# Kernel optimization log

Measured on AMD Instinct MI355X. Metric: run time of the kernel, lower is better.

Reference implementation:

```python
"""Hybrid decoder block: parallel gated branches (Griffin-style merge) of a causal
multi-scale pooling mixer (PoolFormer style) and chunked gated linear attention (GLA),
with sandwich RMSNorm (Gemma-2 style) around both the mixing sub-layer and a SwiGLU FFN.

Input  x: (BATCH, SEQ, D_MODEL) float32
Output  : (BATCH, SEQ, D_MODEL) float32
"""
import jax, jax.numpy as jnp
from jax import lax
import numpy as np

D_MODEL = 2048
BATCH = 4
SEQ = 8192
DEPTH = 1

POOL_WINDOWS = (2, 4, 8, 16)
POOL_GROUPS = 4
POOL_WIDTH = D_MODEL // 2
POOL_GROUP_DIM = POOL_WIDTH // POOL_GROUPS
GLA_HEADS = 4
GLA_KEY_DIM = D_MODEL // 2
GLA_VALUE_DIM = D_MODEL
GLA_HEAD_K = GLA_KEY_DIM // GLA_HEADS
GLA_HEAD_V = GLA_VALUE_DIM // GLA_HEADS
GLA_GATE_RANK = 16
GLA_GATE_TAU = 16.0
GLA_CHUNK = 64
D_FF = -(-8 * D_MODEL // (3 * 256)) * 256
N_BRANCHES = 2
EPS = 1e-6
IN_SIZES = (POOL_WIDTH, GLA_KEY_DIM, GLA_KEY_DIM, GLA_VALUE_DIM, GLA_GATE_RANK, GLA_VALUE_DIM, N_BRANCHES * D_MODEL)
D_IN = sum(IN_SIZES)


def rms_norm(x, g):
    xf = x.astype(jnp.float32)
    y = xf * lax.rsqrt(jnp.mean(xf * xf, axis=-1, keepdims=True) + EPS)
    return (y * g.astype(jnp.float32)).astype(x.dtype)


def split_combined(z):
    idx = [int(i) for i in np.cumsum(IN_SIZES)[:-1]]
    return jnp.split(z, idx, axis=-1)


def pool_mixer(p, w_pool, pool_scale):
    """p: (B,T,POOL_WIDTH). Per group: trailing-window mean (window w) minus token,
    then per-group linear map and per-channel scale."""
    B, T, _ = p.shape
    pg = p.reshape(B, T, POOL_GROUPS, POOL_GROUP_DIM).astype(jnp.float32)
    cs = jnp.concatenate([jnp.zeros((B, 1, POOL_GROUPS, POOL_GROUP_DIM), jnp.float32),
                          jnp.cumsum(pg, axis=1)], axis=1)
    pos = jnp.arange(T)
    outs = []
    for g, w in enumerate(POOL_WINDOWS):
        c = cs[:, :, g]
        lo = jnp.maximum(pos + 1 - w, 0)
        win_sum = c[:, 1:] - jnp.take(c, lo, axis=1)
        count = (pos + 1 - lo).astype(jnp.float32)
        outs.append(win_sum / count[None, :, None] - pg[:, :, g])
    d = jnp.stack(outs, axis=2).astype(p.dtype)
    y = jnp.einsum('btgc,gcd->btgd', d, w_pool).reshape(B, T, POOL_WIDTH)
    return y * pool_scale


def gla_chunked(q, k, v, log_a):
    """q,k,log_a: (B,T,H,dk); v: (B,T,H,dv). Causal gated linear attention:
    S_t = diag(a_t) S_{t-1} + k_t^T v_t,  o_t = q_t S_t. Chunkwise form."""
    B, T, H, dk = q.shape
    dv = v.shape[-1]
    nC = T // GLA_CHUNK
    C = GLA_CHUNK

    def chunks(t):
        return t.astype(jnp.float32).reshape(B, nC, C, H, t.shape[-1]).transpose(1, 0, 3, 2, 4)

    qc = chunks(q) * (dk ** -0.5)
    kc, vc = chunks(k), chunks(v)
    Gc = jnp.cumsum(chunks(log_a), axis=3)
    mask = jnp.tril(jnp.ones((C, C), dtype=bool))

    def step(S, inp):
        qi, ki, vi, Gi = inp
        o_inter = jnp.einsum('bhik,bhkv->bhiv', qi * jnp.exp(Gi), S)
        diff = Gi[:, :, :, None, :] - Gi[:, :, None, :, :]
        decay = jnp.exp(jnp.where(mask[:, :, None], diff, -jnp.inf))
        A = jnp.einsum('bhik,bhjk,bhijk->bhij', qi, ki, decay)
        o_intra = jnp.einsum('bhij,bhjv->bhiv', A, vi)
        G_last = Gi[:, :, -1]
        k_dec = ki * jnp.exp(G_last[:, :, None] - Gi)
        S_new = jnp.exp(G_last)[..., None] * S + jnp.einsum('bhjk,bhjv->bhkv', k_dec, vi)
        return S_new, o_inter + o_intra

    S0 = jnp.zeros((B, H, dk, dv), jnp.float32)
    _, o = lax.scan(step, S0, (qc, kc, vc, Gc))
    return o.transpose(1, 0, 3, 2, 4).reshape(B, T, H, dv).astype(v.dtype)


def setup_inputs(seed: int = 0) -> dict:
    key = jax.random.key(seed)
    ks = jax.random.split(key, 20)
    f32 = jnp.float32
    L = DEPTH

    def nrm(k, shape, fan_in):
        return jax.random.normal(k, shape, f32) * (fan_in ** -0.5)

    def gain(k, shape):
        return 1.0 + 0.05 * jax.random.normal(k, shape, f32)

    return {
        "x": jax.random.normal(ks[0], (BATCH, SEQ, D_MODEL), f32),
        "norm_mix_pre": gain(ks[1], (L, D_MODEL)),
        "w_in": nrm(ks[2], (L, D_MODEL, D_IN), D_MODEL),
        "w_gate_up": nrm(ks[3], (L, GLA_GATE_RANK, GLA_KEY_DIM), GLA_GATE_RANK),
        "b_gate": 0.1 * jax.random.normal(ks[4], (L, GLA_KEY_DIM), f32),
        "w_pool": nrm(ks[5], (L, POOL_GROUPS, POOL_GROUP_DIM, POOL_GROUP_DIM), POOL_GROUP_DIM),
        "pool_scale": gain(ks[6], (L, POOL_WIDTH)),
        "gla_norm": gain(ks[7], (L, GLA_HEAD_V)),
        "w_branch_a": nrm(ks[8], (L, POOL_WIDTH, D_MODEL), POOL_WIDTH),
        "w_branch_b": nrm(ks[9], (L, GLA_VALUE_DIM, D_MODEL), GLA_VALUE_DIM),
        "b_branch_gates": 0.01 * jax.random.normal(ks[10], (L, N_BRANCHES, D_MODEL), f32),
        "w_out": nrm(ks[11], (L, D_MODEL, D_MODEL), D_MODEL),
        "norm_mix_post": gain(ks[12], (L, D_MODEL)),
        "norm_ffn_pre": gain(ks[13], (L, D_MODEL)),
        "w_ffn_gate": nrm(ks[14], (L, D_MODEL, D_FF), D_MODEL),
        "w_ffn_up": nrm(ks[15], (L, D_MODEL, D_FF), D_MODEL),
        "w_ffn_down": nrm(ks[16], (L, D_FF, D_MODEL), D_FF),
        "norm_ffn_post": gain(ks[17], (L, D_MODEL)),
    }


def reference(x, norm_mix_pre, w_in, w_gate_up, b_gate, w_pool, pool_scale, gla_norm,
              w_branch_a, w_branch_b, b_branch_gates, w_out, norm_mix_post,
              norm_ffn_pre, w_ffn_gate, w_ffn_up, w_ffn_down, norm_ffn_post):
    B, T, _ = x.shape
    for l in range(DEPTH):
        h = rms_norm(x, norm_mix_pre[l])
        z = h @ w_in[l]
        p, q, k, v, g_lr, r, gate_logits = split_combined(z)
        y_a = pool_mixer(p, w_pool[l], pool_scale[l]) @ w_branch_a[l]
        log_a = jax.nn.log_sigmoid((g_lr @ w_gate_up[l] + b_gate[l]).astype(jnp.float32)) / GLA_GATE_TAU
        o = gla_chunked(q.reshape(B, T, GLA_HEADS, GLA_HEAD_K),
                        k.reshape(B, T, GLA_HEADS, GLA_HEAD_K),
                        v.reshape(B, T, GLA_HEADS, GLA_HEAD_V),
                        log_a.reshape(B, T, GLA_HEADS, GLA_HEAD_K))
        o = rms_norm(o, gla_norm[l]).reshape(B, T, GLA_VALUE_DIM) * jax.nn.silu(r)
        y_b = o @ w_branch_b[l]
        gates = jax.nn.sigmoid(gate_logits.reshape(B, T, N_BRANCHES, D_MODEL) + b_branch_gates[l])
        mixed = (gates[:, :, 0] * y_a + gates[:, :, 1] * y_b) @ w_out[l]
        x = x + rms_norm(mixed, norm_mix_post[l])
        h = rms_norm(x, norm_ffn_pre[l])
        f = (jax.nn.silu(h @ w_ffn_gate[l]) * (h @ w_ffn_up[l])) @ w_ffn_down[l]
        x = x + rms_norm(f, norm_ffn_post[l])
    return x
```

## Files before the change

kernel.hip:

```cpp
#include <hip/hip_runtime.h>
#include <hip/hip_cooperative_groups.h>
#include <cstdio>
#include <cstdint>
namespace cg = cooperative_groups;

namespace pg8 {
#define PG8_LAS __attribute__((address_space(3)))
typedef unsigned short bf16_t;
typedef short bf16x8 __attribute__((ext_vector_type(8)));
typedef float f32x4 __attribute__((ext_vector_type(4)));
typedef unsigned u32x4 __attribute__((ext_vector_type(4)));
constexpr int BM = 256, BK = 64, HALF = 128, HTB = HALF * BK * 2  , STAGE_BYTES = 8 * HTB, NXCD = 8, WGM = 8;

__host__ __device__ __forceinline__ int lds_byte(int r, int c) { const int st = (r >> 4) * 2 + (c >> 5), rr = r & 15, cc = c & 31, ob = rr * 64 + cc * 2; return st * 1024 + (ob ^ (((ob >> 9) & 1) << 5)); }
__host__ __device__ __forceinline__ void stage_rc(int b, int& R, int& C) { const int st = b / 1024, sb = b % 1024, swz = sb ^ (((sb >> 9) & 1) << 5); R = (st >> 1) * 16 + swz / 64; C = (st & 1) * 32 + (swz % 64) / 2; }
__host__ __device__ __forceinline__ int perm32(int rho) { const int n = rho >> 4, i = rho & 15; return 8 * (i >> 2) + 4 * n + (i & 3); }

struct Unit { int pm, pn; };
struct Gemm { const bf16_t* A; const bf16_t* Bt; int lda, ldb, K; size_t apn; };
struct StaticOrder {
    int nM, nN, nwg, G, c;
    __host__ __device__ void init(int M, int N, int G_, int c_) { nM = M / BM; nN = N / BM; nwg = nM * nN; G = G_; c = c_; }
    __host__ __device__ bool next(int i, Unit& u) const {
        const long L = (long)i * G + c; if (L >= nwg) return false;
// ... 92 lines not shown
            PG8_BAR; PG8_WAIT_L(0); PG8_MMA(1, 0, At, B0); PG8_BAR; PG8_SCHED;
            PG8_STAGE(PG8_SB(1, 1), b3 + hstepB, voffB);
            PG8_WAIT_V(6); PG8_BAR; PG8_MMA(1, 1, At, B1); PG8_BAR;
            }
        }
        if constexpr (ALIGN_EPI) { if (wr == 0) PG8_BAR; }
        if constexpr (!Epi::AFTER_DRAIN) { E(acc, cur, wr, wc, fr, fq); S.done(cur); }
        if (!has_next) break;
#pragma unroll
        for (int a = 0; a < 2; ++a)
#pragma unroll
            for (int b = 0; b < 2; ++b)
#pragma unroll
                for (int m = 0; m < 4; ++m)
#pragma unroll
                    for (int n = 0; n < 2; ++n) acc[a][b][m][n] = (f32x4){0.f, 0.f, 0.f, 0.f};
        cur = nxt; cA = nA; cB = nB; ++ui;
        if constexpr (ALIGN_EPI) { if (wr == 1) PG8_BAR; }
    }
    PG8_WAIT_V(0);
    if constexpr (!ALIGN_EPI) { if (wr == 0) PG8_BAR; }
    PG8_BAR;
    if constexpr (Epi::AFTER_DRAIN) { E.fused(acc, cur, wr, wc, fr, fq, lds, wid, lane); S.done(cur); }
#undef PG8_SA
#undef PG8_SB
#undef PG8_STAGE
#undef PG8_LDA
#undef PG8_LDB
#undef PG8_MMA
#undef PG8_WAIT_V
#undef PG8_WAIT_L
#undef PG8_BAR
#undef PG8_SCHED
}
}


#define LAS __attribute__((address_space(3)))
typedef unsigned short bf16;
typedef unsigned v4u __attribute__((ext_vector_type(4)));
typedef unsigned v2u __attribute__((ext_vector_type(2)));
using pg8::f32x4; using pg8::bf16x8; using pg8::Unit;
#define LDS_WAIT() asm volatile("s_waitcnt lgkmcnt(0)" ::: "memory")
#define BAR_LDS() do { asm volatile("s_waitcnt lgkmcnt(0)" ::: "memory"); __builtin_amdgcn_s_barrier(); asm volatile("" ::: "memory"); } while (0)

constexpr int NB = 4, T = 8192, D = 2048, M = NB * T;
constexpr int PW = 1024, KD = 1024, VD = 2048, HK = 256, HV = 512, FF = 5632, DIN = 11280, NZ = 11264, NGU = 11264, NCH = 128;
constexpr float EPS = 1e-6f;
constexpr int LDS_BYTES = 147456;
constexpr size_t MiB = 1u << 20;
constexpr size_t WS_WIN = 0, WS_WGU = 44 * MiB, WS_WD = 88 * MiB, WS_WB = 110 * MiB, WS_WOUT = 118 * MiB, WS_WA = 126 * MiB, WS_WP = 130 * MiB,
                 WS_GLR = 131 * MiB, WS_XN = 133 * MiB, WS_Z = 261 * MiB;
constexpr size_t Z_P = WS_Z, Z_Q = Z_P + 64 * MiB, Z_K = Z_Q + 64 * MiB, Z_V = Z_K + 64 * MiB, Z_R = Z_V + 128 * MiB, Z_G = Z_R + 128 * MiB, WS_END = Z_G + 256 * MiB;
constexpr size_t WS_CTL = WS_END, CTL_BYTES = 4096, WS_NEED = WS_END + CTL_BYTES;
constexpr int LDS_CTL = 131072 + 1024;
constexpr size_t WS_KDT = WS_XN, WS_QP = WS_XN + 64 * MiB, WS_T = WS_XN, WS_MIX = Z_Q, WS_U = WS_XN, WS_H2 = Z_G, WS_F = WS_Z, WS_FO = WS_Z + 352 * MiB;
constexpr size_t DO_DIFF = 0, DO_AMAT = 64 * MiB, DO_AVEC = 80 * MiB, DO_O = 96 * MiB;

struct Args { const float* in[18]; float* out; unsigned char* ws; };

__device__ __forceinline__ float bflo(unsigned u) { return __uint_as_float(u << 16); }
__device__ __forceinline__ float bfhi(unsigned u) { return __uint_as_float(u & 0xffff0000u); }
typedef float f32x2_t __attribute__((ext_vector_type(2)));
typedef __bf16 bf16x2_t __attribute__((ext_vector_type(2)));
__device__ __forceinline__ unsigned pk_c(float lo, float hi) { f32x2_t v = {lo, hi}; bf16x2_t b = __builtin_convertvector(v, bf16x2_t); return __builtin_bit_cast(unsigned, b); }
__device__ __forceinline__ unsigned pk(float lo, float hi) { return pg8::cvt_pk_bf16(lo, hi); }
__device__ __forceinline__ float sigm(float x) { return 1.f / (1.f + __expf(-x)); }
__device__ __forceinline__ float silu(float x) { return x / (1.f + __expf(-x)); }
__device__ __forceinline__ float wave_sum(float v) {
#pragma unroll
    for (int o = 1; o < 64; o <<= 1) v += __shfl_xor(v, o);
    return v;
}
__device__ __forceinline__ void unpack8(const v4u u, float (&f)[8]) {
    f[0] = bflo(u.x); f[1] = bfhi(u.x); f[2] = bflo(u.y); f[3] = bfhi(u.y); f[4] = bflo(u.z); f[5] = bfhi(u.z); f[6] = bflo(u.w); f[7] = bfhi(u.w);
}
__device__ __forceinline__ v4u pack8(const float (&f)[8]) { v4u u; u.x = pk(f[0], f[1]); u.y = pk(f[2], f[3]); u.z = pk(f[4], f[5]); u.w = pk(f[6], f[7]); return u; }

enum { E_Z = 0, E_POOL = 1, E_YA = 2, E_YB = 3, E_PLAIN = 4, E_SWIGLU = 5 };
template <int MODE> struct Epi {
    static constexpr bool PERM = true, AFTER_DRAIN = false;
    bf16* O; int ldc;
    const bf16* Gt;
    const bf16* Tin;
    const float* vec;
    bf16 *zP, *zQ, *zK, *zV, *zR, *zG;
    __device__ __forceinline__ void operator()(const f32x4 (&acc)[2][2][4][2], const Unit& u, int wr, int wc, int fr, int fq) const {
        const int row0 = u.pm * 256 + wr * 64 + fr, lc = wc * 32 + 8 * fq;
        if constexpr (MODE == E_SWIGLU) {
#pragma unroll
            for (int ai = 0; ai < 2; ++ai)
#pragma unroll
                for (int m = 0; m < 4; ++m) {
                    const f32x4 g0 = acc[ai][0][m][0], g1 = acc[ai][0][m][1], u0 = acc[ai][1][m][0], u1 = acc[ai][1][m][1];
                    v4u w; w.x = pk(silu(g0[0]) * u0[0], silu(g0[1]) * u0[1]); w.y = pk(silu(g0[2]) * u0[2], silu(g0[3]) * u0[3]);
                    w.z = pk(silu(g1[0]) * u1[0], silu(g1[1]) * u1[1]); w.w = pk(silu(g1[2]) * u1[2], silu(g1[3]) * u1[3]);
                    *(v4u*)(O + (size_t)(row0 + ai * 128 + m * 16) * ldc + u.pn * 128 + lc) = w; }
        } else {
            bf16* base = O; int ld = ldc, ct = u.pn * 256, op = 0;
            if constexpr (MODE == E_Z) {
                const int pn = u.pn;
                if (pn < 4) { base = zP; ld = 1024; ct = pn * 256; }
                else if (pn < 8) { base = zQ; ld = 1024; ct = (pn - 4) * 256; op = 1; }
                else if (pn < 12) { base = zK; ld = 1024; ct = (pn - 8) * 256; }
                else if (pn < 20) { base = zV; ld = 2048; ct = (pn - 12) * 256; }
                else if (pn < 28) { base = zR; ld = 2048; ct = (pn - 20) * 256; op = 2; }
                else { base = zG; ld = 4096; ct = (pn - 28) * 256; op = 3; }
// ... 44 lines not shown
    LDS_WAIT(); asm volatile("" ::: "memory");
}

__device__ __forceinline__ void phase0(const Args& a, LAS unsigned char* lds, int tid, int lane, int wave, int G) {
    unsigned char* ws = a.ws;
    LAS float* scr = (LAS float*)(lds + wave * 16384);
    const int gw = blockIdx.x * 8 + wave, NGW = G * 8;
    constexpr int I_IN = 32 * 352, I_GU = 32 * 176, I_D = 88 * 64, I_SQ = 32 * 64, I_A = 16 * 64, I_P = 4 * 4 * 8;
    constexpr int NITEMS = I_IN + 2 * I_GU + I_D + 2 * I_SQ + I_A + I_P;
    for (int it = gw; it < NITEMS; it += NGW) {
        int r = it;
        if (r < I_IN) { const int kb = r / 352, nb = r % 352, nd0 = 32 * nb, ns0 = nd0 < 5120 ? nd0 : nd0 + 16;
            transpose_item(a.in[2], DIN, D, 64 * kb, ns0, (bf16*)(ws + WS_WIN), nd0, scr, lane); continue; } r -= I_IN;
        if (r < I_GU) { const int kb = r / 176, nb = r % 176, c = 32 * nb, nd0 = (c >> 7) * 256 + (c & 127);
            transpose_item(a.in[14], FF, D, 64 * kb, c, (bf16*)(ws + WS_WGU), nd0, scr, lane); continue; } r -= I_GU;
        if (r < I_GU) { const int kb = r / 176, nb = r % 176, c = 32 * nb, nd0 = (c >> 7) * 256 + (c & 127) + 128;
            transpose_item(a.in[15], FF, D, 64 * kb, c, (bf16*)(ws + WS_WGU), nd0, scr, lane); continue; } r -= I_GU;
        if (r < I_D) { const int kb = r / 64, nb = r % 64;
            transpose_item(a.in[16], D, FF, 64 * kb, 32 * nb, (bf16*)(ws + WS_WD), 32 * nb, scr, lane); continue; } r -= I_D;
        if (r < I_SQ) { const int kb = r / 64, nb = r % 64;
            transpose_item(a.in[9], D, D, 64 * kb, 32 * nb, (bf16*)(ws + WS_WB), 32 * nb, scr, lane); continue; } r -= I_SQ;
        if (r < I_SQ) { const int kb = r / 64, nb = r % 64;
            transpose_item(a.in[11], D, D, 64 * kb, 32 * nb, (bf16*)(ws + WS_WOUT), 32 * nb, scr, lane); continue; } r -= I_SQ;
        if (r < I_A) { const int kb = r / 64, nb = r % 64;
            transpose_item(a.in[8], D, PW, 64 * kb, 32 * nb, (bf16*)(ws + WS_WA), 32 * nb, scr, lane); continue; } r -= I_A;
        { const int g = r / 32, rr = r % 32, kb = rr / 8, nb = rr % 8;
            transpose_item(a.in[5] + (size_t)g * 65536, 256, 256, 64 * kb, 32 * nb, (bf16*)(ws + WS_WP) + (size_t)g * 65536, 32 * nb, scr, lane); }
    }
    __syncthreads();
    LAS float* wgt = (LAS float*)lds;
    for (int e = tid; e < 2048 * 4; e += 512) { const int k = e >> 2, q4 = e & 3; const f32x4 v = *(const f32x4*)(a.in[2] + (size_t)k * DIN + 5120 + 4 * q4);
        wgt[(4 * q4 + 0) * 2048 + k] = v[0]; wgt[(4 * q4 + 1) * 2048 + k] = v[1]; wgt[(4 * q4 + 2) * 2048 + k] = v[2]; wgt[(4 * q4 + 3) * 2048 + k] = v[3]; }
    __syncthreads();
    f32x4 gn[8];
#pragma unroll
    for (int j = 0; j < 8; ++j) gn[j] = *(const f32x4*)(a.in[1] + 256 * j + 4 * lane);
    bf16* XN = (bf16*)(ws + WS_XN); float* glr = (float*)(ws + WS_GLR);
    typedef float f32x2 __attribute__((ext_vector_type(2)));
    f32x4 na[8], nb[8];
    if (gw < M / 2) {
#pragma unroll
        for (int j = 0; j < 8; ++j) { na[j] = *(const f32x4*)(a.in[0] + (size_t)(2 * gw) * D + 256 * j + 4 * lane); nb[j] = *(const f32x4*)(a.in[0] + (size_t)(2 * gw + 1) * D + 256 * j + 4 * lane); }
    }
    const int hi = lane >> 5;
    for (int pr = gw; pr < M / 2; pr += NGW) {
        const size_t ra = 2 * (size_t)pr, rb = ra + 1;
        f32x2 xab[8][4]; float ssa = 0.f, ssb = 0.f;
#pragma unroll
        for (int j = 0; j < 8; ++j) {
            const f32x4 va = na[j], vb = nb[j];
            ssa += (va[0] * va[0] + va[1] * va[1]) + (va[2] * va[2] + va[3] * va[3]); ssb += (vb[0] * vb[0] + vb[1] * vb[1]) + (vb[2] * vb[2] + vb[3] * vb[3]);
#pragma unroll
            for (int i = 0; i < 4; ++i) xab[j][i] = (f32x2){va[i] * gn[j][i], vb[i] * gn[j][i]}; }
        { const int nx = pr + NGW;
          if (nx < M / 2) {
#pragma unroll
              for (int j = 0; j < 8; ++j) { na[j] = *(const f32x4*)(a.in[0] + (size_t)(2 * nx) * D + 256 * j + 4 * lane); nb[j] = *(const f32x4*)(a.in[0] + (size_t)(2 * nx + 1) * D + 256 * j + 4 * lane); } } }
        const float rsa = rsqrtf(wave_sum(ssa) * (1.f / D) + EPS), rsb = rsqrtf(wave_sum(ssb) * (1.f / D) + EPS);
#pragma unroll
        for (int j = 0; j < 8; ++j) { v2u wa, wb; wa.x = pk(xab[j][0].x * rsa, xab[j][1].x * rsa); wa.y = pk(xab[j][2].x * rsa, xab[j][3].x * rsa); wb.x = pk(xab[j][0].y * rsb, xab[j][1].y * rsb); wb.y = pk(xab[j][2].y * rsb, xab[j][3].y * rsb);
            *(v2u*)(XN + ra * D + 256 * j + 4 * lane) = wa; *(v2u*)(XN + rb * D + 256 * j + 4 * lane) = wb; }
        float v[16];
#pragma unroll
        for (int jj = 0; jj < 16; ++jj) { f32x2 s0 = {0.f, 0.f}, s1 = {0.f, 0.f};
#pragma unroll
            for (int j = 0; j < 8; ++j) { const f32x4 w = *(const LAS f32x4*)(wgt + jj * 2048 + 256 * j + 4 * lane);
                s0 = xab[j][0] * w[0] + s0; s1 = xab[j][1] * w[1] + s1; s0 = xab[j][2] * w[2] + s0; s1 = xab[j][3] * w[3] + s1; }
            s0 = s0 + s1;
            const float mine = hi ? s0.y : s0.x, send = hi ? s0.x : s0.y;
            v[jj] = mine + __shfl_xor(send, 32); }
#pragma unroll
        for (int st = 0; st < 4; ++st) { const int n = 8 >> st, msk = 16 >> st; const bool b = (lane & msk) != 0;
#pragma unroll
            for (int i = 0; i < n; ++i) { const float mine = b ? v[i + n] : v[i], send = b ? v[i] : v[i + n]; v[i] = mine + __shfl_xor(send, msk); } }
        v[0] += __shfl_xor(v[0], 1);
        if ((lane & 1) == 0) glr[(ra + hi) * 16 + ((lane >> 1) & 15)] = v[0] * (hi ? rsb : rsa);
    }
}

template <int W> __device__ __forceinline__ void pool_block(const bf16* P, bf16* Dd, int tblk, int c8) {
    const int t0 = tblk * 8, pos0 = t0 & (T - 1);
    constexpr int R = W + 7;
    v4u rows[R];
#pragma unroll
    for (int r = 0; r < R; ++r) { const int dt = r - (W - 1); const bool valid = (pos0 + dt) >= 0;
        rows[r] = valid ? *(const v4u*)(P + (size_t)(t0 + dt) * 1024 + c8 * 8) : (v4u){0u, 0u, 0u, 0u}; }
    float s[8];
#pragma unroll
    for (int i = 0; i < 8; ++i) s[i] = 0.f;
#pragma unroll
    for (int r = 0; r < W - 1; ++r) { float f[8]; unpack8(rows[r], f);
#pragma unroll
        for (int i = 0; i < 8; ++i) s[i] += f[i]; }
#pragma unroll
    for (int o = 0; o < 8; ++o) {
        float cur[8]; unpack8(rows[o + W - 1], cur);
#pragma unroll
        for (int i = 0; i < 8; ++i) s[i] += cur[i];
        const int cnt = (pos0 + o + 1 < W) ? pos0 + o + 1 : W; const float inv = 1.f / (float)cnt;
        float d[8];
#pragma unroll
        for (int i = 0; i < 8; ++i) d[i] = s[i] * inv - cur[i];
        *(v4u*)(Dd + (size_t)(t0 + o) * 1024 + c8 * 8) = pack8(d);
        float old[8]; unpack8(rows[o], old);
#pragma unroll
        for (int i = 0; i < 8; ++i) s[i] -= old[i];
    }
}
__device__ __forceinline__ void pool_diff(const bf16* P, bf16* Dd, int lane, int wave, int G) {
    const int gw = blockIdx.x * 8 + wave, NGW = G * 8;
// ... 95 lines not shown
#define GLA_LOAD(cc, S) do { \
        _Pragma("unroll") for (int r = 0; r < 4; ++r) { const int e = tid + 512 * r; rq##S[r] = *(const v4u*)(qbase + (size_t)((cc) * 64 + (e >> 5)) * 1024 + (e & 31) * 8); } \
        _Pragma("unroll") for (int r = 0; r < 4; ++r) rk##S[r] = *(const v4u*)(ktbase + (size_t)(cc) * 16384 + (size_t)(tid + 512 * r) * 8); \
        ra##S = *(const v4u*)(abase + (size_t)(cc) * 4096 + tid * 8); \
        rv##S = *(const v2u*)(vbase + (size_t)((cc) * 64 + (tid >> 3)) * 2048 + (tid & 7) * 4); \
        rav##S = *(const f32x4*)(avbase + (cc) * 256 + (tid & 63) * 4); } while (0)
#define GLA_STEP(c, S) do { \
            _Pragma("unroll") for (int r = 0; r < 4; ++r) { const int e = tid + 512 * r; *(LAS v4u*)(lds + QS + (e >> 5) * 528 + (e & 31) * 16) = rq##S[r]; *(LAS v4u*)(lds + KT + (e >> 3) * 144 + (e & 7) * 16) = rk##S[r]; } \
            *(LAS v4u*)(lds + AS + (tid >> 3) * 144 + (tid & 7) * 16) = ra##S; \
            { LAS unsigned short* vt = (LAS unsigned short*)(lds + VT); const int j = tid >> 3, n0 = 4 * (tid & 7); \
              vt[(n0 + 0) * 72 + j] = (unsigned short)(rv##S.x & 0xffffu); vt[(n0 + 1) * 72 + j] = (unsigned short)(rv##S.x >> 16); \
              vt[(n0 + 2) * 72 + j] = (unsigned short)(rv##S.y & 0xffffu); vt[(n0 + 3) * 72 + j] = (unsigned short)(rv##S.y >> 16); } \
            if (tid < 64) *(LAS f32x4*)(lds + AV + tid * 16) = rav##S; \
            BAR_LDS(); \
            GLA_LOAD(((c) + 2 < NCH ? (c) + 2 : NCH - 1), S); \
            { const int nt = wave & 1, itl = wave >> 1; \
              f32x4 oa = {0.f, 0.f, 0.f, 0.f}, ob = oa; \
              _Pragma("unroll") for (int kk = 0; kk < 8; kk += 2) { \
                  const bf16x8 a0 = *(const LAS bf16x8*)(lds + ST + (16 * nt + l15) * 528 + (32 * kk + 8 * g4) * 2), b0 = *(const LAS bf16x8*)(lds + QS + (16 * itl + l15) * 528 + (32 * kk + 8 * g4) * 2); \
                  const bf16x8 a1 = *(const LAS bf16x8*)(lds + ST + (16 * nt + l15) * 528 + (32 * kk + 32 + 8 * g4) * 2), b1 = *(const LAS bf16x8*)(lds + QS + (16 * itl + l15) * 528 + (32 * kk + 32 + 8 * g4) * 2); \
                  oa = __builtin_amdgcn_mfma_f32_16x16x32_bf16(a0, b0, oa, 0, 0, 0); ob = __builtin_amdgcn_mfma_f32_16x16x32_bf16(a1, b1, ob, 0, 0, 0); } \
              { const bf16x8 a0 = *(const LAS bf16x8*)(lds + VT + (16 * nt + l15) * 144 + (8 * g4) * 2), b0 = *(const LAS bf16x8*)(lds + AS + (16 * itl + l15) * 144 + (8 * g4) * 2); \
                const bf16x8 a1 = *(const LAS bf16x8*)(lds + VT + (16 * nt + l15) * 144 + (32 + 8 * g4) * 2), b1 = *(const LAS bf16x8*)(lds + AS + (16 * itl + l15) * 144 + (32 + 8 * g4) * 2); \
                oa = __builtin_amdgcn_mfma_f32_16x16x32_bf16(a0, b0, oa, 0, 0, 0); ob = __builtin_amdgcn_mfma_f32_16x16x32_bf16(a1, b1, ob, 0, 0, 0); } \
              oa = oa + ob; \
              v2u w; w.x = pk_c(oa[0], oa[1]); w.y = pk_c(oa[2], oa[3]); \
              *(v2u*)(obase + (size_t)((c) * 64 + 16 * itl + l15) * 2048 + 16 * nt + 4 * g4) = w; } \
            asm volatile("" ::: "memory"); \
            _Pragma("unroll") for (int kt = 0; kt < 2; ++kt) { \
                const f32x4 dec = *(const LAS f32x4*)(lds + AV + (32 * wave + 16 * kt + 4 * g4) * 4); \
                const bf16x8 ka0 = *(const LAS bf16x8*)(lds + KT + (32 * wave + 16 * kt + l15) * 144 + (8 * g4) * 2), ka1 = *(const LAS bf16x8*)(lds + KT + (32 * wave + 16 * kt + l15) * 144 + (32 + 8 * g4) * 2); \
                _Pragma("unroll") for (int nt = 0; nt < 2; ++nt) { \
                    const bf16x8 vb0 = *(const LAS bf16x8*)(lds + VT + (16 * nt + l15) * 144 + (8 * g4) * 2), vb1 = *(const LAS bf16x8*)(lds + VT + (16 * nt + l15) * 144 + (32 + 8 * g4) * 2); \
                    f32x4 sv = sacc[kt][nt] * dec; \
                    sv = __builtin_amdgcn_mfma_f32_16x16x32_bf16(ka0, vb0, sv, 0, 0, 0); sv = __builtin_amdgcn_mfma_f32_16x16x32_bf16(ka1, vb1, sv, 0, 0, 0); \
                    sacc[kt][nt] = sv; } } \
            BAR_LDS(); \
            _Pragma("unroll") for (int kt = 0; kt < 2; ++kt) \
                _Pragma("unroll") for (int nt = 0; nt < 2; ++nt) { const f32x4 sv = sacc[kt][nt]; v2u w; w.x = pk_c(sv[0], sv[1]); w.y = pk_c(sv[2], sv[3]); \
                    *(LAS v2u*)(lds + ST + (16 * nt + l15) * 528 + (32 * wave + 16 * kt + 4 * g4) * 2) = w; } \
        } while (0)
        GLA_LOAD(0, 0); GLA_LOAD(1, 1);
        for (int c = 0; c < NCH; c += 2) { GLA_STEP(c, 0); GLA_STEP(c + 1, 1); }
#undef GLA_LOAD
#undef GLA_STEP
        __syncthreads();
    }
}

__device__ __forceinline__ void on_pass(const Args& a, int lane, int wave, int G) {
    const bf16* O = (const bf16*)((unsigned char*)a.out + DO_O); bf16* ON = (bf16*)(a.ws + Z_V); const bf16* R = (const bf16*)(a.ws + Z_R);
    const f32x4 gA = *(const f32x4*)(a.in[7] + 8 * lane), gB = *(const f32x4*)(a.in[7] + 8 * lane + 4);
    const int gw = blockIdx.x * 8 + wave, NGW = G * 8;
    for (int row = gw; row < M; row += NGW) {
        const bf16* o = O + (size_t)row * 2048 + 8 * lane; bf16* on = ON + (size_t)row * 2048 + 8 * lane; const bf16* r = R + (size_t)row * 2048 + 8 * lane;
        v4u ov[4], rv[4];
#pragma unroll
        for (int j = 0; j < 4; ++j) { ov[j] = *(const v4u*)(o + 512 * j); rv[j] = *(const v4u*)(r + 512 * j); }
#pragma unroll
        for (int j = 0; j < 4; ++j) { float f[8], s[8]; unpack8(ov[j], f); unpack8(rv[j], s); float ss = 0.f;
#pragma unroll
            for (int i = 0; i < 8; ++i) ss += f[i] * f[i];
            const float rs = rsqrtf(wave_sum(ss) * (1.f / 512.f) + EPS);
#pragma unroll
            for (int i = 0; i < 4; ++i) { f[i] = f[i] * rs * gA[i] * s[i]; f[4 + i] = f[4 + i] * rs * gB[i] * s[4 + i]; }
            *(v4u*)(on + 512 * j) = pack8(f); }
    }
}
template <int MODE> __device__ __forceinline__ void res_pass(const float* xin, const bf16* U, const float* g1p, const float* g2p, float* out, bf16* H2, int lane, int wave, int G) {
    f32x4 g1[4][2], g2[4][2];
#pragma unroll
    for (int j = 0; j < 4; ++j)
#pragma unroll
        for (int q = 0; q < 2; ++q) { g1[j][q] = *(const f32x4*)(g1p + 512 * j + 8 * lane + 4 * q); if (MODE == 0) g2[j][q] = *(const f32x4*)(g2p + 512 * j + 8 * lane + 4 * q); }
    const int gw = blockIdx.x * 8 + wave, NGW = G * 8;
    for (int row = gw; row < M; row += NGW) {
        const size_t ro = (size_t)row * 2048 + 8 * lane;
        v4u uv[4]; f32x4 xv[4][2];
#pragma unroll
        for (int j = 0; j < 4; ++j) { uv[j] = *(const v4u*)(U + ro + 512 * j); xv[j][0] = *(const f32x4*)(xin + ro + 512 * j); xv[j][1] = *(const f32x4*)(xin + ro + 512 * j + 4); }
        float uf[4][8]; float ss = 0.f;
#pragma unroll
        for (int j = 0; j < 4; ++j) { unpack8(uv[j], uf[j]);
#pragma unroll
            for (int i = 0; i < 8; ++i) ss += uf[j][i] * uf[j][i]; }
        const float rs = rsqrtf(wave_sum(ss) * (1.f / 2048.f) + EPS);
        float s1 = 0.f;
#pragma unroll
        for (int j = 0; j < 4; ++j)
#pragma unroll
            for (int q = 0; q < 2; ++q)
#pragma unroll
                for (int i = 0; i < 4; ++i) { const float v = xv[j][q][i] + uf[j][4 * q + i] * rs * g1[j][q][i]; xv[j][q][i] = v; s1 += v * v; }
#pragma unroll
        for (int j = 0; j < 4; ++j) { *(f32x4*)(out + ro + 512 * j) = xv[j][0]; *(f32x4*)(out + ro + 512 * j + 4) = xv[j][1]; }
        if (MODE == 0) {
            const float r1 = rsqrtf(wave_sum(s1) * (1.f / 2048.f) + EPS);
#pragma unroll
            for (int j = 0; j < 4; ++j) { float f[8];
#pragma unroll
                for (int i = 0; i < 4; ++i) { f[i] = xv[j][0][i] * r1 * g2[j][0][i]; f[4 + i] = xv[j][1][i] * r1 * g2[j][1][i]; }
                *(v4u*)(H2 + ro + 512 * j) = pack8(f); }
        }
    }
}

#ifndef PH_MASK
#define PH_MASK 0xffff
#endif
#define PH(n) ((PH_MASK >> (n)) & 1)
#ifndef DBL_MASK
#define DBL_MASK 0x0
#endif
#define REP(k) (((DBL_MASK >> (k)) & 1) ? 2 : 1)
#define RUN(k, ...) for (int rep_ = 0; rep_ < REP(k); ++rep_) { if (rep_) { __syncthreads(); grid.sync(); } __VA_ARGS__ }
typedef const __attribute__((address_space(4))) Args* ArgsP;
__device__ __forceinline__ ArgsP get_args() { ArgsP p = (ArgsP)__builtin_amdgcn_kernarg_segment_ptr(); asm volatile("" : "+s"(p)); return p; }
__global__ void __launch_bounds__(512, 2) fwd_kernel(Args a_unused) {
    extern __shared__ __attribute__((aligned(16))) unsigned char lds_raw[];
    LAS unsigned char* lds = (LAS unsigned char*)lds_raw;
    cg::grid_group grid = cg::this_grid();
    const int wave_s = __builtin_amdgcn_readfirstlane(threadIdx.x >> 6); int tid, lane, wave; const int G = gridDim.x;
#define LAUNDER() do { unsigned m_ = ~0u; int w_ = wave_s; asm volatile("" : "+s"(m_), "+s"(w_)); lane = (int)__builtin_amdgcn_mbcnt_hi(m_, __builtin_amdgcn_mbcnt_lo(m_, 0u)); wave = w_; tid = (wave << 6) | lane; } while (0)
    { ArgsP ap0 = get_args(); unsigned* ctl = (unsigned*)(ap0->ws + WS_CTL);
      if (threadIdx.x == 0) { const unsigned xcc = (unsigned)__builtin_amdgcn_s_getreg((3 << 11) | 20) & 0xFu; const unsigned rank = atomicAdd(ctl + 64 * (xcc & 7u), 1u);
          volatile LAS unsigned* lc = (volatile LAS unsigned*)(lds + LDS_CTL); lc[0] = xcc; lc[1] = rank; lc[2] = blockIdx.x; } }
#define PHASE_ARGS() ArgsP ap_ = get_args(); Args a; _Pragma("unroll") for (int i_ = 0; i_ < 18; ++i_) a.in[i_] = ap_->in[i_]; a.out = ap_->out; a.ws = ap_->ws; unsigned char* const ws = a.ws; (void)ws; const int vc = __builtin_amdgcn_readfirstlane((int)((volatile LAS unsigned*)(lds + LDS_CTL))[2]); (void)vc
    typedef pg8::StaticOrder SO;
#if PH(0)
    LAUNDER();
    { PHASE_ARGS();
    RUN(0, phase0(a, lds, tid, lane, wave, G); )
    }
#endif
    grid.sync();
    { ArgsP ap0 = get_args(); unsigned* ctl = (unsigned*)(ap0->ws + WS_CTL);
      if (threadIdx.x == 0) { volatile LAS unsigned* lc = (volatile LAS unsigned*)(lds + LDS_CTL); bool ok = (G % 8) == 0;
          for (int x = 0; x < 8; ++x) ok = ok && (__hip_atomic_load(ctl + 64 * x, __ATOMIC_RELAXED, __HIP_MEMORY_SCOPE_AGENT) == (unsigned)(G / 8));
          const unsigned xcc = lc[0], rank = lc[1]; lc[2] = (ok && xcc < 8u) ? xcc + 8u * rank : blockIdx.x; }
      __syncthreads(); }
#if PH(1)
    LAUNDER();
    { PHASE_ARGS();
    RUN(1, { pg8::Gemm g{(const bf16*)(ws + WS_XN), (const bf16*)(ws + WS_WIN), D, D, D, 0}; SO S; S.init(M, NZ, G, vc);
      Epi<E_Z> E{}; E.vec = a.in[10]; E.zP = (bf16*)(ws + Z_P); E.zQ = (bf16*)(ws + Z_Q); E.zK = (bf16*)(ws + Z_K); E.zV = (bf16*)(ws + Z_V); E.zR = (bf16*)(ws + Z_R); E.zG = (bf16*)(ws + Z_G);
      pg8::gemm_phase<Epi<E_Z>, SO, true, true>(lds, g, S, E, tid); } )
    }
#endif
    grid.sync();
#if PH(2)
    LAUNDER();
    { PHASE_ARGS();
    RUN(2, pool_diff((const bf16*)(ws + Z_P), (bf16*)((unsigned char*)a.out + DO_DIFF), lane, wave, G); )
    RUN(3, gla_prepass(a, lds, tid, lane, wave, G); )
    }
#endif
    grid.sync();
#if PH(3)
    LAUNDER();
    { PHASE_ARGS();
    RUN(4, gla_seq(a, lds, tid, lane, wave, G, vc); )
    RUN(5, { pg8::Gemm g{(const bf16*)((unsigned char*)a.out + DO_DIFF), (const bf16*)(ws + WS_WP), PW, 256, 256, 512}; SO S; S.init(M, PW, G, vc);
      Epi<E_POOL> E{}; E.O = (bf16*)(ws + Z_P); E.ldc = PW; E.vec = a.in[6];
      pg8::gemm_phase<Epi<E_POOL>, SO, true, true>(lds, g, S, E, tid); } )
    }
#endif
    grid.sync();
#if PH(4)
    LAUNDER();
    { PHASE_ARGS();
    RUN(6, on_pass(a, lane, wave, G); )
    RUN(7, { pg8::Gemm g{(const bf16*)(ws + Z_P), (const bf16*)(ws + WS_WA), PW, PW, PW, 0}; SO S; S.init(M, D, G, vc);
      Epi<E_YA> E{}; E.O = (bf16*)(ws + WS_T); E.ldc = D; E.Gt = (const bf16*)(ws + Z_G);
      pg8::gemm_phase<Epi<E_YA>, SO, true, true>(lds, g, S, E, tid); } )
    }
#endif
    grid.sync();
#if PH(5)
    LAUNDER();
    { PHASE_ARGS();
    RUN(8, { pg8::Gemm g{(const bf16*)(ws + Z_V), (const bf16*)(ws + WS_WB), D, D, D, 0}; SO S; S.init(M, D, G, vc);
      Epi<E_YB> E{}; E.O = (bf16*)(ws + WS_MIX); E.Tin = (const bf16*)(ws + WS_T); E.ldc = D; E.Gt = (const bf16*)(ws + Z_G) + 2048;
      pg8::gemm_phase<Epi<E_YB>, SO, true, true>(lds, g, S, E, tid); } )
    }
#endif
    grid.sync();
#if PH(6)
    LAUNDER();
    { PHASE_ARGS();
    RUN(9, { pg8::Gemm g{(const bf16*)(ws + WS_MIX), (const bf16*)(ws + WS_WOUT), D, D, D, 0}; SO S; S.init(M, D, G, vc);
      Epi<E_PLAIN> E{}; E.O = (bf16*)(ws + WS_U); E.ldc = D;
      pg8::gemm_phase<Epi<E_PLAIN>, SO, true, true>(lds, g, S, E, tid); } )
    }
#endif
    grid.sync();
#if PH(7)
    LAUNDER();
    { PHASE_ARGS();
    RUN(10, res_pass<0>(a.in[0], (const bf16*)(ws + WS_U), a.in[12], a.in[13], a.out, (bf16*)(ws + WS_H2), lane, wave, G); )
    }
#endif
    grid.sync();
#if PH(8)
    LAUNDER();
    { PHASE_ARGS();
    RUN(11, { pg8::Gemm g{(const bf16*)(ws + WS_H2), (const bf16*)(ws + WS_WGU), D, D, D, 0}; SO S; S.init(M, NGU, G, vc);
      Epi<E_SWIGLU> E{}; E.O = (bf16*)(ws + WS_F); E.ldc = FF;
      pg8::gemm_phase<Epi<E_SWIGLU>, SO, true, true>(lds, g, S, E, tid); } )
    }
#endif
    grid.sync();
#if PH(9)
    LAUNDER();
    { PHASE_ARGS();
    RUN(12, { pg8::Gemm g{(const bf16*)(ws + WS_F), (const bf16*)(ws + WS_WD), FF, FF, FF, 0}; SO S; S.init(M, D, G, vc);
      Epi<E_PLAIN> E{}; E.O = (bf16*)(ws + WS_FO); E.ldc = D;
      pg8::gemm_phase<Epi<E_PLAIN>, SO, true, true>(lds, g, S, E, tid); } )
    }
#endif
    grid.sync();
#if PH(10)
    LAUNDER();
    { PHASE_ARGS();
    res_pass<1>(a.out, (const bf16*)(ws + WS_FO), a.in[17], nullptr, a.out, nullptr, lane, wave, G);
    }
#endif
}

extern "C" void kernel_launch(void* const* d_in, const int* in_sizes, int n_in, void* d_out, int out_size, void* d_ws, size_t ws_size, hipStream_t stream) {
    static int grid = 0;
    if (grid == 0) {
        if (n_in != 18 || in_sizes[0] != M * D || out_size != M * D || ws_size < WS_NEED) {
            fprintf(stderr, "kernel_launch: unexpected shapes (n_in %d in0 %d out %d ws %zu need %zu)\n", n_in, n_in > 0 ? in_sizes[0] : -1, out_size, ws_size, (size_t)WS_END); grid = -1; return; }
        int dev = 0, cus = 0, per_cu = 0;
        hipGetDevice(&dev); hipDeviceGetAttribute(&cus, hipDeviceAttributeMultiprocessorCount, dev);
        hipFuncSetAttribute((const void*)fwd_kernel, hipFuncAttributeMaxDynamicSharedMemorySize, LDS_BYTES);
        if (hipOccupancyMaxActiveBlocksPerMultiprocessor(&per_cu, (const void*)fwd_kernel, 512, LDS_BYTES) != hipSuccess || per_cu < 1) per_cu = 1;
        (void)hipGetLastError();
        grid = cus * per_cu;
    }
    if (grid < 0) return;
    (void)hipMemsetAsync((unsigned char*)d_ws + WS_CTL, 0, CTL_BYTES, stream);
    Args a{};
    for (int i = 0; i < 18; ++i) a.in[i] = (const float*)d_in[i];
    a.out = (float*)d_out; a.ws = (unsigned char*)d_ws;
    void* args[] = {&a};
    hipError_t e = hipLaunchCooperativeKernel((const void*)fwd_kernel, dim3(grid), dim3(512), args, LDS_BYTES, stream);
    if (e != hipSuccess) fprintf(stderr, "cooperative launch failed: %s (grid %d)\n", hipGetErrorString(e), grid);
}
```

Before: 4.991 ms.

## Replace cooperative grid syncs with hierarchical per-XCD atomic barrier and prefetch rows

Replaces most cooperative-groups grid.sync calls with a custom two-level barrier: blocks first arrive on a per-XCD counter, then one representative per XCD arrives on a top-level counter, with spin-waits using s_sleep and a timeout escape. This is meant to cut the cost of each grid-wide barrier by reducing contention on a single global counter. It also makes the RMSNorm input load unconditional (clamping the next row index) and adds software prefetch of the next row in the output-norm pass. The custom barrier relies on careful fence and ordering semantics and on the XCC id register, and it has a timeout fallback that could let blocks proceed early if it fires.

```diff
diff --git a/kernel.hip b/kernel.hip
--- a/kernel.hip
+++ b/kernel.hip
@@ -168,7 +168,7 @@
 constexpr size_t WS_WIN = 0, WS_WGU = 44 * MiB, WS_WD = 88 * MiB, WS_WB = 110 * MiB, WS_WOUT = 118 * MiB, WS_WA = 126 * MiB, WS_WP = 130 * MiB,
                  WS_GLR = 131 * MiB, WS_XN = 133 * MiB, WS_Z = 261 * MiB;
 constexpr size_t Z_P = WS_Z, Z_Q = Z_P + 64 * MiB, Z_K = Z_Q + 64 * MiB, Z_V = Z_K + 64 * MiB, Z_R = Z_V + 128 * MiB, Z_G = Z_R + 128 * MiB, WS_END = Z_G + 256 * MiB;
-constexpr size_t WS_CTL = WS_END, CTL_BYTES = 4096, WS_NEED = WS_END + CTL_BYTES;
+constexpr size_t WS_CTL = WS_END, CTL_BYTES = 32768, CTL_BAR_OFF = 4096, WS_NEED = WS_END + CTL_BYTES;
 constexpr int LDS_CTL = 131072 + 1024;
 constexpr size_t WS_KDT = WS_XN, WS_QP = WS_XN + 64 * MiB, WS_T = WS_XN, WS_MIX = Z_Q, WS_U = WS_XN, WS_H2 = Z_G, WS_F = WS_Z, WS_FO = WS_Z + 352 * MiB;
 constexpr size_t DO_DIFF = 0, DO_AMAT = 64 * MiB, DO_AVEC = 80 * MiB, DO_O = 96 * MiB;
@@ -319,10 +319,9 @@
             ssa += (va[0] * va[0] + va[1] * va[1]) + (va[2] * va[2] + va[3] * va[3]); ssb += (vb[0] * vb[0] + vb[1] * vb[1]) + (vb[2] * vb[2] + vb[3] * vb[3]);
 #pragma unroll
             for (int i = 0; i < 4; ++i) xab[j][i] = (f32x2){va[i] * gn[j][i], vb[i] * gn[j][i]}; }
-        { const int nx = pr + NGW;
-          if (nx < M / 2) {
-#pragma unroll
-              for (int j = 0; j < 8; ++j) { na[j] = *(const f32x4*)(a.in[0] + (size_t)(2 * nx) * D + 256 * j + 4 * lane); nb[j] = *(const f32x4*)(a.in[0] + (size_t)(2 * nx + 1) * D + 256 * j + 4 * lane); } } }
+        { const int nx = (pr + NGW < M / 2) ? pr + NGW : pr;
+#pragma unroll
+          for (int j = 0; j < 8; ++j) { na[j] = *(const f32x4*)(a.in[0] + (size_t)(2 * nx) * D + 256 * j + 4 * lane); nb[j] = *(const f32x4*)(a.in[0] + (size_t)(2 * nx + 1) * D + 256 * j + 4 * lane); } }
         const float rsa = rsqrtf(wave_sum(ssa) * (1.f / D) + EPS), rsb = rsqrtf(wave_sum(ssb) * (1.f / D) + EPS);
 #pragma unroll
         for (int j = 0; j < 8; ++j) { v2u wa, wb; wa.x = pk(xab[j][0].x * rsa, xab[j][1].x * rsa); wa.y = pk(xab[j][2].x * rsa, xab[j][3].x * rsa); wb.x = pk(xab[j][0].y * rsb, xab[j][1].y * rsb); wb.y = pk(xab[j][2].y * rsb, xab[j][3].y * rsb);
@@ -524,13 +523,21 @@
     const bf16* O = (const bf16*)((unsigned char*)a.out + DO_O); bf16* ON = (bf16*)(a.ws + Z_V); const bf16* R = (const bf16*)(a.ws + Z_R);
     const f32x4 gA = *(const f32x4*)(a.in[7] + 8 * lane), gB = *(const f32x4*)(a.in[7] + 8 * lane + 4);
     const int gw = blockIdx.x * 8 + wave, NGW = G * 8;
+    v4u ov[4], rv[4];
+    if (gw < M) {
+#pragma unroll
+        for (int j = 0; j < 4; ++j) { ov[j] = *(const v4u*)(O + (size_t)gw * 2048 + 8 * lane + 512 * j); rv[j] = *(const v4u*)(R + (size_t)gw * 2048 + 8 * lane + 512 * j); }
+    }
     for (int row = gw; row < M; row += NGW) {
-        const bf16* o = O + (size_t)row * 2048 + 8 * lane; bf16* on = ON + (size_t)row * 2048 + 8 * lane; const bf16* r = R + (size_t)row * 2048 + 8 * lane;
-        v4u ov[4], rv[4];
-#pragma unroll
-        for (int j = 0; j < 4; ++j) { ov[j] = *(const v4u*)(o + 512 * j); rv[j] = *(const v4u*)(r + 512 * j); }
-#pragma unroll
-        for (int j = 0; j < 4; ++j) { float f[8], s[8]; unpack8(ov[j], f); unpack8(rv[j], s); float ss = 0.f;
+        bf16* on = ON + (size_t)row * 2048 + 8 * lane;
+        v4u oc[4], rc[4];
+#pragma unroll
+        for (int j = 0; j < 4; ++j) { oc[j] = ov[j]; rc[j] = rv[j]; }
+        { const int nx = (row + NGW < M) ? row + NGW : row;
+#pragma unroll
+          for (int j = 0; j < 4; ++j) { ov[j] = *(const v4u*)(O + (size_t)nx * 2048 + 8 * lane + 512 * j); rv[j] = *(const v4u*)(R + (size_t)nx * 2048 + 8 * lane + 512 * j); } }
+#pragma unroll
+        for (int j = 0; j < 4; ++j) { float f[8], s[8]; unpack8(oc[j], f); unpack8(rc[j], s); float ss = 0.f;
 #pragma unroll
             for (int i = 0; i < 8; ++i) ss += f[i] * f[i];
             const float rs = rsqrtf(wave_sum(ss) * (1.f / 512.f) + EPS);
@@ -575,6 +582,72 @@
                 *(v4u*)(H2 + ro + 512 * j) = pack8(f); }
         }
     }
+}
+
+#define XB_TMO      128
+#define XB_XCNT(j)  (256  + 64 * (j))
+#define XB_XSUB(j)  (1280 + 64 * (j))
+#define XB_XGEN(j)  (2304 + 64 * (j))
+#define XB_TOP      3328
+#define XB_TOPGEN   3392
+#define XCD_BAR_WORDS 3456
+#define XB_SPIN_CAP (1u << 18)
+
+__device__ __forceinline__ unsigned xb_ld(unsigned* p)              { return __hip_atomic_load(p, __ATOMIC_RELAXED, __HIP_MEMORY_SCOPE_AGENT); }
+__device__ __forceinline__ unsigned xb_add(unsigned* p, unsigned v) { return __hip_atomic_fetch_add(p, v, __ATOMIC_RELAXED, __HIP_MEMORY_SCOPE_AGENT); }
+__device__ __forceinline__ unsigned xb_xcc_id() { return (unsigned)__builtin_amdgcn_s_getreg((3 << 11) | 20) & 0xFu; }
+#define XB_SPIN(cond, bar) do { unsigned _sp = 0; while (cond) { __builtin_amdgcn_s_sleep(1); \
+    if ((++_sp & 255u) == 0u) { if (xb_ld(&(bar)[XB_TMO])) break; if (_sp > XB_SPIN_CAP) { atomicAdd(&(bar)[XB_TMO], 1u); break; } } } } while (0)
+
+struct XcdBarrier {
+    unsigned* bar; unsigned x;
+    volatile LAS unsigned* st;
+};
+
+__device__ __forceinline__ void xcd_barrier_post(unsigned* bar, bool t0) {
+    if (t0) (void)xb_add(&bar[XB_XCNT(xb_xcc_id())], 1u);
+}
+__device__ __forceinline__ void xcd_barrier_complete(unsigned* bar, unsigned x, unsigned& nloc, unsigned& nx) {
+    const unsigned G = gridDim.x * gridDim.y * gridDim.z;
+    unsigned sum, cnt, mine, sp = 0u;
+    for (;;) {
+        sum = 0u; cnt = 0u; mine = 0u;
+#pragma unroll
+        for (unsigned j = 0; j < 16; ++j) { const unsigned c = xb_ld(&bar[XB_XCNT(j)]); sum += c; cnt += (c > 0u) ? 1u : 0u; mine = (j == x) ? c : mine; }
+        if (sum == G) break;
+        __builtin_amdgcn_s_sleep(1);
+        if ((++sp & 255u) == 0u) { if (xb_ld(&bar[XB_TMO])) break; if (sp > XB_SPIN_CAP) { atomicAdd(&bar[XB_TMO], 1u); break; } }
+    }
+    nloc = mine > 0u ? mine : 1u; nx = cnt > 0u ? cnt : 1u;
+}
+
+__device__ __forceinline__ void xcd_barrier(const XcdBarrier& b, const bool t0) {
+    asm volatile("s_waitcnt vmcnt(0)" ::: "memory");
+    __syncthreads();
+    if (t0) {
+        unsigned* bar = b.bar;
+        __builtin_amdgcn_s_waitcnt(0);
+        unsigned nloc = b.st[0], nx = b.st[1];
+        if (nloc == 0u) { xcd_barrier_complete(bar, b.x, nloc, nx); b.st[0] = nloc; b.st[1] = nx; }
+        const unsigned old = xb_add(&bar[XB_XSUB(b.x)], 1u);
+        const unsigned gen = old / nloc;
+        if (old + 1u == (gen + 1u) * nloc) {
+            __builtin_amdgcn_fence(__ATOMIC_RELEASE, "agent");
+            asm volatile("s_waitcnt vmcnt(0)" ::: "memory");
+            const unsigned og = xb_add(&bar[XB_TOP], 1u);
+            const unsigned tg = og / nx;
+            if (og + 1u == (tg + 1u) * nx) xb_add(&bar[XB_TOPGEN], 1u);
+            else XB_SPIN(xb_ld(&bar[XB_TOPGEN]) == tg, bar);
+            __builtin_amdgcn_fence(__ATOMIC_ACQUIRE, "agent");
+            xb_add(&bar[XB_XGEN(b.x)], 1u);
+            asm volatile("s_waitcnt vmcnt(0)" ::: "memory");
+        } else {
+            XB_SPIN(xb_ld(&bar[XB_XGEN(b.x)]) == gen, bar);
+            __builtin_amdgcn_fence(__ATOMIC_ACQUIRE, "agent");
+            asm volatile("s_waitcnt vmcnt(0)" ::: "memory");
+        }
+    }
+    __syncthreads();
 }
 
 #ifndef PH_MASK
@@ -596,7 +669,9 @@
 #define LAUNDER() do { unsigned m_ = ~0u; int w_ = wave_s; asm volatile("" : "+s"(m_), "+s"(w_)); lane = (int)__builtin_amdgcn_mbcnt_hi(m_, __builtin_amdgcn_mbcnt_lo(m_, 0u)); wave = w_; tid = (wave << 6) | lane; } while (0)
     { ArgsP ap0 = get_args(); unsigned* ctl = (unsigned*)(ap0->ws + WS_CTL);
       if (threadIdx.x == 0) { const unsigned xcc = (unsigned)__builtin_amdgcn_s_getreg((3 << 11) | 20) & 0xFu; const unsigned rank = atomicAdd(ctl + 64 * (xcc & 7u), 1u);
-          volatile LAS unsigned* lc = (volatile LAS unsigned*)(lds + LDS_CTL); lc[0] = xcc; lc[1] = rank; lc[2] = blockIdx.x; } }
+          volatile LAS unsigned* lc = (volatile LAS unsigned*)(lds + LDS_CTL); lc[0] = xcc; lc[1] = rank; lc[2] = blockIdx.x; lc[8] = 0u; lc[9] = 0u; }
+      xcd_barrier_post((unsigned*)(ap0->ws + WS_CTL + CTL_BAR_OFF), threadIdx.x == 0); }
+#define GRID_BAR() do { XcdBarrier xb_; xb_.bar = (unsigned*)(get_args()->ws + WS_CTL + CTL_BAR_OFF); xb_.x = xb_xcc_id(); xb_.st = (volatile LAS unsigned*)(lds + LDS_CTL) + 8; xcd_barrier(xb_, wave_s == 0 && __builtin_amdgcn_mbcnt_hi(~0u, __builtin_amdgcn_mbcnt_lo(~0u, 0u)) == 0u); } while (0)
 #define PHASE_ARGS() ArgsP ap_ = get_args(); Args a; _Pragma("unroll") for (int i_ = 0; i_ < 18; ++i_) a.in[i_] = ap_->in[i_]; a.out = ap_->out; a.ws = ap_->ws; unsigned char* const ws = a.ws; (void)ws; const int vc = __builtin_amdgcn_readfirstlane((int)((volatile LAS unsigned*)(lds + LDS_CTL))[2]); (void)vc
     typedef pg8::StaticOrder SO;
 #if PH(0)
@@ -619,7 +694,7 @@
       pg8::gemm_phase<Epi<E_Z>, SO, true, true>(lds, g, S, E, tid); } )
     }
 #endif
-    grid.sync();
+    GRID_BAR();
 #if PH(2)
     LAUNDER();
     { PHASE_ARGS();
@@ -627,7 +702,7 @@
     RUN(3, gla_prepass(a, lds, tid, lane, wave, G); )
     }
 #endif
-    grid.sync();
+    GRID_BAR();
 #if PH(3)
     LAUNDER();
     { PHASE_ARGS();
@@ -637,7 +712,7 @@
       pg8::gemm_phase<Epi<E_POOL>, SO, true, true>(lds, g, S, E, tid); } )
     }
 #endif
-    grid.sync();
+    GRID_BAR();
 #if PH(4)
     LAUNDER();
     { PHASE_ARGS();
@@ -647,7 +722,7 @@
       pg8::gemm_phase<Epi<E_YA>, SO, true, true>(lds, g, S, E, tid); } )
     }
 #endif
-    grid.sync();
+    GRID_BAR();
 #if PH(5)
     LAUNDER();
     { PHASE_ARGS();
@@ -656,7 +731,7 @@
       pg8::gemm_phase<Epi<E_YB>, SO, true, true>(lds, g, S, E, tid); } )
     }
 #endif
-    grid.sync();
+    GRID_BAR();
 #if PH(6)
     LAUNDER();
     { PHASE_ARGS();
@@ -665,14 +740,14 @@
       pg8::gemm_phase<Epi<E_PLAIN>, SO, true, true>(lds, g, S, E, tid); } )
     }
 #endif
-    grid.sync();
+    GRID_BAR();
 #if PH(7)
     LAUNDER();
     { PHASE_ARGS();
     RUN(10, res_pass<0>(a.in[0], (const bf16*)(ws + WS_U), a.in[12], a.in[13], a.out, (bf16*)(ws + WS_H2), lane, wave, G); )
     }
 #endif
-    grid.sync();
+    GRID_BAR();
 #if PH(8)
     LAUNDER();
     { PHASE_ARGS();
@@ -681,7 +756,7 @@
       pg8::gemm_phase<Epi<E_SWIGLU>, SO, true, true>(lds, g, S, E, tid); } )
     }
 #endif
-    grid.sync();
+    GRID_BAR();
 #if PH(9)
     LAUNDER();
     { PHASE_ARGS();
@@ -690,7 +765,7 @@
       pg8::gemm_phase<Epi<E_PLAIN>, SO, true, true>(lds, g, S, E, tid); } )
     }
 #endif
-    grid.sync();
+    GRID_BAR();
 #if PH(10)
     LAUNDER();
     { PHASE_ARGS();
```

Result: faster. 4.893 ms (-2.0%).
